# Performance work log

Hardware: AMD Instinct MI355X
Metric: run time of the kernel (lower is better)

Reference implementation:

```python
"""Hybrid decoder trunk: DEPTH layers of a Griffin-style parallel-branch hybrid block.

Per layer (pre-RMSNorm everywhere, plain residual adds):
  x += 0.5 * SwiGLU_1(rms(x))                                   (macaron half-step FFN)
  u  = rms(x); P = u @ W_in   (one combined projection, columns partitioned among
       pool groups | RG-LRU input | RG-LRU gelu gate | FoX q,k,v | FoX forget logits | merge gates)
  A  = multi-scale causal pooling (windows 2,4,8,16 per channel group) - x, per-group linear, scale
  B  = causal depthwise conv(4) -> RG-LRU scan, times gelu gate
  C  = forgetting attention (softmax + cumulative log-forget bias), 128-query blocks
  x += (sig(gA)*A@Ua + sig(gB)*B@Ub + sig(gC)*C@Uc) @ W_o      (per-channel sigmoid merge)
  x += CrossAttn(rms(x), rms(mem))                              (4 heads into 256 memory tokens)
  x += 0.5 * SwiGLU_2(rms(x))
Final RMSNorm.

Inputs: x (BATCH, SEQ, D_MODEL) f32, mem (BATCH, 256, D_MODEL) f32, per-layer weights stacked on a
leading DEPTH axis. Output: (BATCH, SEQ, D_MODEL).
"""
import jax, jax.numpy as jnp
from jax import lax

D_MODEL = 1024
BATCH = 2
SEQ = 8192
DEPTH = 2

N_MEM = 256
POOL_WINDOWS = (2, 4, 8, 16)
POOL_GROUPS = 4
POOL_W = D_MODEL // 2
POOL_GW = POOL_W // POOL_GROUPS
LRU_W = D_MODEL
LRU_HEADS = 8
LRU_HD = LRU_W // LRU_HEADS
CONV_W = 4
LRU_C = 8.0
FOX_HEADS = 8
FOX_HD = 64
FOX_W = FOX_HEADS * FOX_HD
Q_BLOCK = 128
X_HEADS = 4
X_HD = D_MODEL // X_HEADS
D_FF = ((8 * D_MODEL // 3 + 127) // 128) * 128
N_BRANCH = 3
EPS = 1e-6
IN_SIZES = (POOL_W, LRU_W, LRU_W, FOX_W, FOX_W, FOX_W, FOX_HEADS, N_BRANCH * D_MODEL)
IN_W = sum(IN_SIZES)


def rmsnorm(x, g):
    xf = x.astype(jnp.float32)
    y = xf * lax.rsqrt(jnp.mean(xf * xf, axis=-1, keepdims=True) + EPS)
    return (y * g.astype(jnp.float32)).astype(x.dtype)


def swiglu(h, w_in, w_out):
    a, b = jnp.split(h @ w_in, 2, axis=-1)
    return (jax.nn.silu(a) * b) @ w_out


def pool_mixer(xa, w_grp, scale):
    B, S, _ = xa.shape
    xf = xa.astype(jnp.float32)
    cs = jnp.pad(jnp.cumsum(xf, axis=1), ((0, 0), (1, 0), (0, 0)))
    pos = jnp.arange(1, S + 1, dtype=jnp.float32)
    outs = []
    for g, w in enumerate(POOL_WINDOWS):
        c = cs[:, :, g * POOL_GW:(g + 1) * POOL_GW]
        lo = jnp.pad(c[:, :S + 1 - w], ((0, 0), (w - 1, 0), (0, 0)))
        cnt = jnp.minimum(pos, float(w))[None, :, None]
        outs.append((c[:, 1:] - lo) / cnt)
    mean = jnp.concatenate(outs, axis=-1)
    d = (mean - xf).astype(xa.dtype).reshape(B, S, POOL_GROUPS, POOL_GW)
    y = jnp.einsum('bsgc,gcd->bsgd', d, w_grp).reshape(B, S, POOL_W)
    return y * scale


def causal_depthwise_conv(x, w, b):
    S = x.shape[1]
    xp = jnp.pad(x, ((0, 0), (CONV_W - 1, 0), (0, 0)))
    y = b
    for k in range(CONV_W):
        y = y + xp[:, k:k + S] * w[k]
    return y


def rglru(xb, w_a, b_a, w_x, b_x, lam):
    B, S, _ = xb.shape
    xh = xb.reshape(B, S, LRU_HEADS, LRU_HD)
    r = jax.nn.sigmoid(jnp.einsum('bshc,hcd->bshd', xh, w_a).reshape(B, S, LRU_W) + b_a)
    i = jax.nn.sigmoid(jnp.einsum('bshc,hcd->bshd', xh, w_x).reshape(B, S, LRU_W) + b_x)
    log_a = -LRU_C * r.astype(jnp.float32) * jax.nn.softplus(-lam.astype(jnp.float32))
    a = jnp.exp(log_a)
    mult = jnp.sqrt(-jnp.expm1(2.0 * log_a))
    u = mult * (i * xb).astype(jnp.float32)

    def combine(l, rr):
        a1, b1 = l
        a2, b2 = rr
        return a1 * a2, a2 * b1 + b2

    _, h = lax.associative_scan(combine, (a, u), axis=1)
    return h.astype(xb.dtype)


def forgetting_attention(q, k, v, logf):
    B, S, _ = q.shape
    nb = S // Q_BLOCK
    q = q.reshape(B, S, FOX_HEADS, FOX_HD).transpose(0, 2, 1, 3)
    k = k.reshape(B, S, FOX_HEADS, FOX_HD).transpose(0, 2, 1, 3)
    v = v.reshape(B, S, FOX_HEADS, FOX_HD).transpose(0, 2, 1, 3)
    c = jnp.cumsum(logf.astype(jnp.float32), axis=1).transpose(0, 2, 1)
    qb = q.reshape(B, FOX_HEADS, nb, Q_BLOCK, FOX_HD).transpose(2, 0, 1, 3, 4)
    cb = c.reshape(B, FOX_HEADS, nb, Q_BLOCK).transpose(2, 0, 1, 3)
    starts = jnp.arange(nb, dtype=jnp.int32) * Q_BLOCK
    kpos = jnp.arange(S, dtype=jnp.int32)
    scale = FOX_HD ** -0.5

    def block(args):
        qi, ci, start = args
        s = jnp.einsum('bhqd,bhkd->bhqk', qi, k).astype(jnp.float32) * scale
        s = s + ci[..., None] - c[:, :, None, :]
        qpos = start + jnp.arange(Q_BLOCK, dtype=jnp.int32)
        s = jnp.where(kpos[None, :] <= qpos[:, None], s, -jnp.inf)
        p = jax.nn.softmax(s, axis=-1).astype(v.dtype)
        return jnp.einsum('bhqk,bhkd->bhqd', p, v)

    o = lax.map(block, (qb, cb, starts))
    return o.transpose(1, 0, 3, 2, 4).reshape(B, S, FOX_W)


def memory_cross_attention(h, m, w_q, w_kv, w_o):
    B, S, _ = h.shape
    q = (h @ w_q).reshape(B, S, X_HEADS, X_HD)
    k, v = jnp.split(m @ w_kv, 2, axis=-1)
    k = k.reshape(B, -1, X_HEADS, X_HD)
    v = v.reshape(B, -1, X_HEADS, X_HD)
    s = jnp.einsum('bshd,bmhd->bhsm', q, k).astype(jnp.float32) * (X_HD ** -0.5)
    p = jax.nn.softmax(s, axis=-1).astype(v.dtype)
    o = jnp.einsum('bhsm,bmhd->bshd', p, v).reshape(B, S, D_MODEL)
    return o @ w_o


def setup_inputs(seed: int = 0) -> dict:
    key = jax.random.key(seed)
    ks = iter(jax.random.split(key, 64))
    f32 = jnp.float32

    def dense(shape, fan_in):
        return jax.random.normal(next(ks), shape, f32) * (fan_in ** -0.5)

    def gain(shape):
        return 1.0 + 0.02 * jax.random.normal(next(ks), shape, f32)

    def bias(shape, s=0.01):
        return s * jax.random.normal(next(ks), shape, f32)

    L, D = DEPTH, D_MODEL
    a0 = jax.random.uniform(next(ks), (L, LRU_W), f32, 0.9, 0.999)
    s0 = a0 ** (1.0 / LRU_C)
    lru_lambda = jnp.log(s0) - jnp.log1p(-s0)
    return {
        "x": jax.random.normal(next(ks), (BATCH, SEQ, D), f32),
        "mem": jax.random.normal(next(ks), (BATCH, N_MEM, D), f32),
        "g_ffn1": gain((L, D)),
        "w_ffn1_in": dense((L, D, 2 * D_FF), D),
        "w_ffn1_out": dense((L, D_FF, D), D_FF),
        "g_mix": gain((L, D)),
        "w_in": dense((L, D, IN_W), D),
        "b_f": 2.0 + 0.5 * jax.random.normal(next(ks), (L, FOX_HEADS), f32),
        "b_gate": bias((L, N_BRANCH * D)),
        "w_pool": dense((L, POOL_GROUPS, POOL_GW, POOL_GW), POOL_GW),
        "pool_scale": gain((L, POOL_W)),
        "w_up_a": dense((L, POOL_W, D), POOL_W),
        "conv_w": dense((L, CONV_W, LRU_W), CONV_W),
        "conv_b": bias((L, LRU_W)),
        "w_rg_a": dense((L, LRU_HEADS, LRU_HD, LRU_HD), LRU_HD),
        "b_rg_a": bias((L, LRU_W)),
        "w_rg_x": dense((L, LRU_HEADS, LRU_HD, LRU_HD), LRU_HD),
        "b_rg_x": bias((L, LRU_W)),
        "lru_lambda": lru_lambda,
        "w_up_b": dense((L, LRU_W, D), LRU_W),
        "w_up_c": dense((L, FOX_W, D), FOX_W),
        "w_o": dense((L, D, D), D),
        "g_cross": gain((L, D)),
        "g_mem": gain((L, D)),
        "w_xq": dense((L, D, D), D),
        "w_xkv": dense((L, D, 2 * D), D),
        "w_xo": dense((L, D, D), D),
        "g_ffn2": gain((L, D)),
        "w_ffn2_in": dense((L, D, 2 * D_FF), D),
        "w_ffn2_out": dense((L, D_FF, D), D_FF),
        "g_final": gain((D,)),
    }


def reference(x, mem, g_ffn1, w_ffn1_in, w_ffn1_out, g_mix, w_in, b_f, b_gate, w_pool, pool_scale,
              w_up_a, conv_w, conv_b, w_rg_a, b_rg_a, w_rg_x, b_rg_x, lru_lambda, w_up_b, w_up_c, w_o,
              g_cross, g_mem, w_xq, w_xkv, w_xo, g_ffn2, w_ffn2_in, w_ffn2_out, g_final):
    B, S, D = x.shape
    offs = []
    acc = 0
    for n in IN_SIZES[:-1]:
        acc += n
        offs.append(acc)
    for l in range(DEPTH):
        x = x + 0.5 * swiglu(rmsnorm(x, g_ffn1[l]), w_ffn1_in[l], w_ffn1_out[l])
        u = rmsnorm(x, g_mix[l])
        xa, xb, gb, q, k, v, fl, gl = jnp.split(u @ w_in[l], offs, axis=-1)
        y_a = pool_mixer(xa, w_pool[l], pool_scale[l]) @ w_up_a[l]
        xb = causal_depthwise_conv(xb, conv_w[l], conv_b[l])
        h_b = rglru(xb, w_rg_a[l], b_rg_a[l], w_rg_x[l], b_rg_x[l], lru_lambda[l])
        y_b = (h_b * jax.nn.gelu(gb)) @ w_up_b[l]
        logf = jax.nn.log_sigmoid((fl + b_f[l]).astype(jnp.float32))
        y_c = forgetting_attention(q, k, v, logf) @ w_up_c[l]
        g = jax.nn.sigmoid(gl + b_gate[l]).reshape(B, S, N_BRANCH, D)
        merged = g[:, :, 0] * y_a + g[:, :, 1] * y_b + g[:, :, 2] * y_c
        x = x + merged @ w_o[l]
        x = x + memory_cross_attention(rmsnorm(x, g_cross[l]), rmsnorm(mem, g_mem[l]),
                                       w_xq[l], w_xkv[l], w_xo[l])
        x = x + 0.5 * swiglu(rmsnorm(x, g_ffn2[l]), w_ffn2_in[l], w_ffn2_out[l])
    return rmsnorm(x, g_final)
```

## Files before the change

kernel.hip:

```cpp
#include <hip/hip_runtime.h>
#include <hip/hip_cooperative_groups.h>
#include <cstdio>
#include <cstdint>
namespace cg = cooperative_groups;
namespace pg8 {
#define PG8_LAS __attribute__((address_space(3)))
typedef unsigned short bf16_t;
typedef short bf16x8 __attribute__((ext_vector_type(8)));
typedef float f32x4 __attribute__((ext_vector_type(4)));
typedef unsigned u32x4 __attribute__((ext_vector_type(4)));
constexpr int BM = 256, BK = 64, HALF = 128, HTB = HALF * BK * 2  , STAGE_BYTES = 8 * HTB, NXCD = 8, WGM = 8;

__host__ __device__ __forceinline__ int lds_byte(int r, int c) { const int st = (r >> 4) * 2 + (c >> 5), rr = r & 15, cc = c & 31, ob = rr * 64 + cc * 2; return st * 1024 + (ob ^ (((ob >> 9) & 1) << 5)); }
__host__ __device__ __forceinline__ void stage_rc(int b, int& R, int& C) { const int st = b / 1024, sb = b % 1024, swz = sb ^ (((sb >> 9) & 1) << 5); R = (st >> 1) * 16 + swz / 64; C = (st & 1) * 32 + (swz % 64) / 2; }
__host__ __device__ __forceinline__ int perm32(int rho) { const int n = rho >> 4, i = rho & 15; return 8 * (i >> 2) + 4 * n + (i & 3); }

struct Unit { int pm, pn; };
struct Gemm { const bf16_t* A; const bf16_t* Bt; int M, N, K, lda, ldb, a_pn_off; };

struct StaticOrder {
    int nM, nN, nwg, G, c;
    __host__ __device__ __forceinline__ void init(int M, int N, int G_, int c_) { nM = M / BM; nN = N / BM; nwg = nM * nN; G = G_; c = c_; }
    __host__ __device__ __forceinline__ bool next(int i, Unit& u) const {
        const long L = (long)i * G + c; if (L >= nwg) return false;
        int wgid = (int)L; { const int q = nwg / NXCD, r = nwg % NXCD, xcd = wgid % NXCD, off = wgid / NXCD; wgid = (xcd < r ? xcd * (q + 1) : r * (q + 1) + (xcd - r) * q) + off; }
        const int nig = WGM * nN, gid = wgid / nig, fm = gid * WGM, gsz = (nM - fm) < WGM ? (nM - fm) : WGM;
        u.pm = fm + ((wgid % nig) % gsz); u.pn = (wgid % nig) / gsz; return true;
    }
    __device__ __forceinline__ void a_ready(const Unit&) const {}
    __device__ __forceinline__ void done(const Unit&) const {}
};

__device__ __forceinline__ unsigned cvt_pk_bf16(float lo, float hi) { unsigned r; asm volatile("v_cvt_pk_bf16_f32 %0, %1, %2" : "=v"(r) : "v"(lo), "v"(hi)); return r; }
__device__ __forceinline__ float bperm(float v, int srclane) { return __int_as_float(__builtin_amdgcn_ds_bpermute(srclane << 2, __float_as_int(v))); }
typedef float f32x2 __attribute__((ext_vector_type(2)));
typedef unsigned u32x2 __attribute__((ext_vector_type(2)));
__device__ __forceinline__ float fsig(float v) { return __builtin_amdgcn_rcpf(1.f + __expf(-v)); }
__device__ __forceinline__ float fsilu(float v) { return v * fsig(v); }
__device__ __forceinline__ float fgelu_tanh(float v) { return v * fsig(1.5957691216057308f * (v + 0.044715f * v * v * v)); }
__device__ __forceinline__ float bf_lo(unsigned w) { return __uint_as_float(w << 16); }
__device__ __forceinline__ float bf_hi(unsigned w) { return __uint_as_float(w & 0xffff0000u); }
__device__ __forceinline__ float rstd_of(const float* ss, int row) { const f32x4 a = *(const f32x4*)(ss + (size_t)row * 4); return rsqrtf(((a[0] + a[1]) + (a[2] + a[3])) * (1.0f / 1024.0f) + 1e-6f); }
__device__ __forceinline__ u32x4 pack8(const f32x4 v0, const f32x4 v1) { u32x4 w; w.x = cvt_pk_bf16(v0[0], v0[1]); w.y = cvt_pk_bf16(v0[2], v0[3]); w.z = cvt_pk_bf16(v1[0], v1[1]); w.w = cvt_pk_bf16(v1[2], v1[3]); return w; }

__device__ __forceinline__ void rstd8(const float* ss, int row0, float sc, float (&rs)[2][4]) {
    f32x4 pa[2][4];
#pragma unroll
    for (int ai = 0; ai < 2; ++ai)
#pragma unroll
        for (int m = 0; m < 4; ++m) pa[ai][m] = *(const f32x4*)(ss + (size_t)(row0 + ai * HALF + m * 16) * 4);
#pragma unroll
    for (int ai = 0; ai < 2; ++ai)
#pragma unroll
        for (int m = 0; m < 4; ++m) { const f32x4 a = pa[ai][m]; rs[ai][m] = rsqrtf(((a[0] + a[1]) + (a[2] + a[3])) * (1.0f / 1024.0f) + 1e-6f) * sc; }
    __builtin_amdgcn_sched_barrier(0);
}

struct OneUnit { int pm, pn;
    __device__ __forceinline__ bool next(int i, Unit& u) const { if (i) return false; u.pm = pm; u.pn = pn; return true; }
    __device__ __forceinline__ void a_ready(const Unit&) const {}
    __device__ __forceinline__ void done(const Unit&) const {} };

struct EpiSwiglu { static constexpr bool PERM = true, AFTER_DRAIN = false; bf16_t* H; const float* ss; int ldh;
    __device__ __forceinline__ void operator()(const f32x4 (&acc)[2][2][4][2], const Unit& u, int wr, int wc, int fr, int fq) const {
        const int row0 = u.pm * BM + wr * 64 + fr, col0 = u.pn * HALF + wc * 32 + 8 * fq; float rsv[2][4]; rstd8(ss, row0, 1.f, rsv);
#pragma unroll
        for (int ai = 0; ai < 2; ++ai)
#pragma unroll
            for (int m = 0; m < 4; ++m) { const int row = row0 + ai * HALF + m * 16; const float rs = rsv[ai][m];
                f32x4 o0, o1;
#pragma unroll
                for (int i = 0; i < 4; ++i) { o0[i] = fsilu(acc[ai][0][m][0][i] * rs) * (acc[ai][1][m][0][i] * rs); o1[i] = fsilu(acc[ai][0][m][1][i] * rs) * (acc[ai][1][m][1][i] * rs); }
                *(u32x4*)(H + (size_t)row * ldh + col0) = pack8(o0, o1); __builtin_amdgcn_sched_barrier(0); }
    }
};
struct EpiResid { static constexpr bool PERM = false, AFTER_DRAIN = true; float* x; bf16_t* xb; float* ss; float scale;
    __device__ __forceinline__ void fused(f32x4 (&acc)[2][2][4][2], const Unit& u, int wr, int wc, int fr, int fq, PG8_LAS unsigned char* lds, int wid, int lane) const {
        float scl = scale; asm volatile("" : "+v"(scl)); const int row0 = u.pm * BM + wr * 64 + fr, col0 = u.pn * BM + wc * 32 + 4 * fq;
        PG8_LAS float* P = (PG8_LAS float*)lds;
#pragma unroll
        for (int ai = 0; ai < 2; ++ai)
#pragma unroll
            for (int m = 0; m < 4; ++m) { const int row = row0 + ai * HALF + m * 16; float q = 0.f;
#pragma unroll
                for (int bj = 0; bj < 2; ++bj)
#pragma unroll
                    for (int n = 0; n < 2; ++n) { const size_t off = (size_t)row * 1024 + col0 + bj * HALF + n * 16;
                        f32x4 v = *(const f32x4*)(x + off) + acc[ai][bj][m][n] * scl; *(f32x4*)(x + off) = v;
                        u32x2 w; w.x = cvt_pk_bf16(v[0], v[1]); w.y = cvt_pk_bf16(v[2], v[3]); *(u32x2*)(xb + off) = w;
                        q += (v[0] * v[0] + v[1] * v[1]) + (v[2] * v[2] + v[3] * v[3]); }
// ... 37 lines not shown
#pragma unroll
                        for (int i = 0; i < 4; ++i) { v0[i] = fgelu_tanh(v0[i]); v1[i] = fgelu_tanh(v1[i]); } }
                    *(u32x4*)(dst + (size_t)row * ld + col0 + bj * HALF) = pack8(v0, v1); __builtin_amdgcn_sched_barrier(0); } }
    }
};
struct EpiGate { static constexpr bool PERM = true, AFTER_DRAIN = false; bf16_t* stash; const float* bg; const float* ss;
    __device__ __forceinline__ void operator()(const f32x4 (&acc)[2][2][4][2], const Unit& u, int wr, int wc, int fr, int fq) const {
        const int row0 = u.pm * BM + wr * 64 + fr, col0 = u.pn * BM + wc * 32 + 8 * fq; int tid_o = threadIdx.x; asm volatile("" : "+v"(tid_o)); const int tid = tid_o;
        f32x4 bv[2][2];
#pragma unroll
        for (int bj = 0; bj < 2; ++bj)
#pragma unroll
            for (int n = 0; n < 2; ++n) bv[bj][n] = *(const f32x4*)(bg + col0 + bj * HALF + 4 * n);
        float rsv[2][4]; rstd8(ss, row0, 1.f, rsv);
#pragma unroll
        for (int ai = 0; ai < 2; ++ai)
#pragma unroll
            for (int m = 0; m < 4; ++m) { const float rs = rsv[ai][m];
#pragma unroll
                for (int bj = 0; bj < 2; ++bj) { f32x4 v0 = acc[ai][bj][m][0] * rs + bv[bj][0], v1 = acc[ai][bj][m][1] * rs + bv[bj][1];
#pragma unroll
                    for (int i = 0; i < 4; ++i) { v0[i] = fsig(v0[i]); v1[i] = fsig(v1[i]); }
                    *(u32x4*)(stash + ((size_t)((ai * 4 + m) * 2 + bj) * 512 + tid) * 8) = pack8(v0, v1); __builtin_amdgcn_sched_barrier(0); } }
    }
};
struct EpiMerge { static constexpr bool PERM = true, AFTER_DRAIN = false; const bf16_t* stash; bf16_t* mg; int first;
    __device__ __forceinline__ void operator()(const f32x4 (&acc)[2][2][4][2], const Unit& u, int wr, int wc, int fr, int fq) const {
        const int row0 = u.pm * BM + wr * 64 + fr, col0 = u.pn * BM + wc * 32 + 8 * fq; int tid_o = threadIdx.x; asm volatile("" : "+v"(tid_o)); const int tid = tid_o;
#pragma unroll
        for (int ai = 0; ai < 2; ++ai) { u32x4 gw[4][2], ow[4][2];
#pragma unroll
            for (int m = 0; m < 4; ++m)
#pragma unroll
                for (int bj = 0; bj < 2; ++bj) { gw[m][bj] = *(const u32x4*)(stash + ((size_t)((ai * 4 + m) * 2 + bj) * 512 + tid) * 8);
                    ow[m][bj] = first ? (u32x4){0u, 0u, 0u, 0u} : *(const u32x4*)(mg + (size_t)(row0 + ai * HALF + m * 16) * 1024 + col0 + bj * HALF); }
            __builtin_amdgcn_sched_barrier(0);
#pragma unroll
            for (int m = 0; m < 4; ++m)
#pragma unroll
                for (int bj = 0; bj < 2; ++bj) { const u32x4 g = gw[m][bj], o = ow[m][bj]; f32x4 v0 = acc[ai][bj][m][0], v1 = acc[ai][bj][m][1];
                    v0[0] = v0[0] * bf_lo(g.x) + bf_lo(o.x); v0[1] = v0[1] * bf_hi(g.x) + bf_hi(o.x); v0[2] = v0[2] * bf_lo(g.y) + bf_lo(o.y); v0[3] = v0[3] * bf_hi(g.y) + bf_hi(o.y);
                    v1[0] = v1[0] * bf_lo(g.z) + bf_lo(o.z); v1[1] = v1[1] * bf_hi(g.z) + bf_hi(o.z); v1[2] = v1[2] * bf_lo(g.w) + bf_lo(o.w); v1[3] = v1[3] * bf_hi(g.w) + bf_hi(o.w);
                    *(u32x4*)(mg + (size_t)(row0 + ai * HALF + m * 16) * 1024 + col0 + bj * HALF) = pack8(v0, v1); }
            __builtin_amdgcn_sched_barrier(0); }
    }
};
struct EpiKV { static constexpr bool PERM = true, AFTER_DRAIN = false; bf16_t* kx; bf16_t* vt;
    __device__ __forceinline__ void operator()(const f32x4 (&acc)[2][2][4][2], const Unit& u, int wr, int wc, int fr, int fq) const {
        if (u.pn < 4) { const int row0 = u.pm * BM + wr * 64 + fr, col0 = u.pn * BM + wc * 32 + 8 * fq;
#pragma unroll
            for (int ai = 0; ai < 2; ++ai)
#pragma unroll
                for (int m = 0; m < 4; ++m)
#pragma unroll
                    for (int bj = 0; bj < 2; ++bj) *(u32x4*)(kx + (size_t)(row0 + ai * HALF + m * 16) * 1024 + col0 + bj * HALF) = pack8(acc[ai][bj][m][0], acc[ai][bj][m][1]);
        } else { const int h = u.pn - 4, b = u.pm; bf16_t* base = vt + (size_t)(b * 4 + h) * 65536;
#pragma unroll
            for (int ai = 0; ai < 2; ++ai)
#pragma unroll
                for (int m = 0; m < 4; ++m) { const int mr = ai * HALF + wr * 64 + m * 16 + fr;
#pragma unroll
                    for (int bj = 0; bj < 2; ++bj) { bf16_t* p = base + (size_t)(bj * HALF + wc * 32 + 8 * fq) * 256 + mr; asm volatile("" : "+v"(p));
#pragma unroll
                        for (int n = 0; n < 2; ++n)
#pragma unroll
                            for (int i = 0; i < 4; ++i) p[(4 * n + i) * 256] = (bf16_t)(cvt_pk_bf16(acc[ai][bj][m][n][i], 0.f) & 0xffffu);
                        __builtin_amdgcn_sched_barrier(0); } }
        }
// ... 369 lines not shown
#undef w1i
#undef w1o
#undef gm
#undef win
#undef wpool
#undef psc
#undef wua
#undef wra
#undef wrx
#undef wub
#undef wuc
#undef wo
#undef gc
#undef gmem
#undef wxq
#undef wxkv
#undef wxo
#undef g2
#undef w2i
#undef w2o
__device__ __forceinline__ void phase_fl(const bf16* xb, const float* wfl, const float* bfv, const float* ss, float* logf, int gw, int NGW, int lane) {
    for (int r = gw; r < M; r += NGW) {
        float acc[8];
#pragma unroll
        for (int h = 0; h < 8; ++h) acc[h] = 0.f;
#pragma unroll
        for (int j = 0; j < 2; ++j) { const int k0 = 8 * lane + 512 * j; const v4u xv = *(const v4u*)(xb + (size_t)r * D + k0);
            float xf[8]; xf[0] = __uint_as_float(xv.x << 16); xf[1] = __uint_as_float(xv.x & 0xffff0000u); xf[2] = __uint_as_float(xv.y << 16); xf[3] = __uint_as_float(xv.y & 0xffff0000u);
            xf[4] = __uint_as_float(xv.z << 16); xf[5] = __uint_as_float(xv.z & 0xffff0000u); xf[6] = __uint_as_float(xv.w << 16); xf[7] = __uint_as_float(xv.w & 0xffff0000u);
#pragma unroll
            for (int h = 0; h < 8; ++h) { const f32x4 w0 = *(const f32x4*)(wfl + h * 1024 + k0), w1 = *(const f32x4*)(wfl + h * 1024 + k0 + 4);
                acc[h] += (xf[0] * w0.x + xf[1] * w0.y) + (xf[2] * w0.z + xf[3] * w0.w) + (xf[4] * w1.x + xf[5] * w1.y) + (xf[6] * w1.z + xf[7] * w1.w); } }
        const float rs = pg8::rstd_of(ss, r);
#pragma unroll
        for (int h = 0; h < 8; ++h) { const float z = wave_sum(acc[h], lane) * rs + bfv[h]; const float ls = -(fmaxf(-z, 0.f) + flog1p(__expf(-fabsf(z)))); if (lane == h) logf[(size_t)r * 8 + h] = ls; }
    }
}
__device__ __forceinline__ void cumsum_bh(const float* logf, float* ctil, int bh, LAS float* red) {
    int tid_o = threadIdx.x; asm volatile("" : "+v"(tid_o)); const int tid = tid_o, lane = tid & 63, wid = tid >> 6;
    const int b = bh >> 3, h = bh & 7; const float* src = logf + ((size_t)b * SEQ + 16 * tid) * 8 + h; float v[16]; float s = 0.f;
#pragma unroll
    for (int i = 0; i < 16; ++i) { v[i] = src[(size_t)i * 8]; s += v[i]; }
    float incl = s;
#pragma unroll
    for (int o = 1; o < 64; o <<= 1) { const float t = bperm(incl, lane - o); if (lane >= o) incl += t; }
    if (lane == 63) red[wid] = incl;
    __syncthreads();
    float base = 0.f;
#pragma unroll
    for (int w = 0; w < 8; ++w) if (w < wid) base += red[w];
    float run = base + incl - s; float* dst = ctil + (size_t)bh * SEQ + 16 * tid;
#pragma unroll
    for (int i = 0; i < 16; ++i) { run += v[i]; dst[i] = run * 1.4426950408889634f; }
    __syncthreads();
}
__device__ __forceinline__ void unpk8(const v4u xv, float (&xf)[8]) { xf[0] = __uint_as_float(xv.x << 16); xf[1] = __uint_as_float(xv.x & 0xffff0000u); xf[2] = __uint_as_float(xv.y << 16); xf[3] = __uint_as_float(xv.y & 0xffff0000u);
    xf[4] = __uint_as_float(xv.z << 16); xf[5] = __uint_as_float(xv.z & 0xffff0000u); xf[6] = __uint_as_float(xv.w << 16); xf[7] = __uint_as_float(xv.w & 0xffff0000u); }
template <int W> __device__ __forceinline__ void pool_item(const bf16* xa, bf16* ya, int m0, int cgi) {
    const int t0 = m0 & (SEQ - 1); v4u rw[W + 7];
#pragma unroll
    for (int a = 0; a < W + 7; ++a) { const int tl = a - (W - 1); rw[a] = (t0 + tl >= 0) ? *(const v4u*)(xa + (size_t)(m0 + tl) * 512 + 8 * cgi) : (v4u){0u, 0u, 0u, 0u}; }
    float s[8];
#pragma unroll
    for (int i = 0; i < 8; ++i) s[i] = 0.f;
#pragma unroll
    for (int a = 0; a < W - 1; ++a) { float xf[8]; unpk8(rw[a], xf);
#pragma unroll
        for (int i = 0; i < 8; ++i) s[i] += xf[i]; }
// ... 12 lines not shown
    for (int idx = gtid; idx < (M / 8) * 64; idx += nthr) { const int c16 = idx & 15, rl = (idx >> 4) & 3, g = (idx >> 6) & 3, rh = idx >> 8; const int m0 = (rh * 4 + rl) * 8, cgi = g * 16 + c16;
        if (g == 0) pool_item<2>(xa, ya, m0, cgi); else if (g == 1) pool_item<4>(xa, ya, m0, cgi); else if (g == 2) pool_item<8>(xa, ya, m0, cgi); else pool_item<16>(xa, ya, m0, cgi); }
}
__device__ __forceinline__ int crow16(int r, int hi) { return (r & 3) + 8 * (r >> 2) + 4 * hi; }
template <bool FINAL>
__device__ __forceinline__ void lru_item(LAS unsigned char* lds, int b, int hp, int ck, const bf16* xl, bf16* gg, const float* cw, const float* cb, const bf16* WaT, const bf16* WxT,
                                         const float* ba, const float* bx, const float* lam, float* summ) {
    int tid_o = threadIdx.x; asm volatile("" : "+v"(tid_o)); const int tid = tid_o, lane = tid & 63, wid = tid >> 6, r32 = lane & 31, hi = lane >> 5;
    const int t0 = ck * 128; const size_t m0 = (size_t)b * SEQ + t0; const int ch0 = hp * 256;
    constexpr int XP = 264;
    LAS bf16* xc = (LAS bf16*)lds; LAS float* h0s = (LAS float*)(lds + 128 * XP * 2);
    {
        const int cgi = tid & 31, tq = tid >> 5, c = ch0 + 8 * cgi;
        float w[4][8], bb[8];
#pragma unroll
        for (int k = 0; k < 4; ++k) { const f32x4 a = *(const f32x4*)(cw + k * 1024 + c), d = *(const f32x4*)(cw + k * 1024 + c + 4); w[k][0] = a.x; w[k][1] = a.y; w[k][2] = a.z; w[k][3] = a.w; w[k][4] = d.x; w[k][5] = d.y; w[k][6] = d.z; w[k][7] = d.w; }
        { const f32x4 a = *(const f32x4*)(cb + c), d = *(const f32x4*)(cb + c + 4); bb[0] = a.x; bb[1] = a.y; bb[2] = a.z; bb[3] = a.w; bb[4] = d.x; bb[5] = d.y; bb[6] = d.z; bb[7] = d.w; }
        v4u rw[11];
#pragma unroll
        for (int i = 0; i < 11; ++i) { const int tl = tq * 8 - 3 + i; rw[i] = (t0 + tl >= 0) ? *(const v4u*)(xl + (size_t)((long)m0 + tl) * 1024 + c) : (v4u){0u, 0u, 0u, 0u}; }
#pragma unroll
        for (int o = 0; o < 8; ++o) { float y[8];
#pragma unroll
            for (int j = 0; j < 8; ++j) y[j] = bb[j];
#pragma unroll
            for (int k = 0; k < 4; ++k) { const v4u xv = rw[o + k];
                y[0] += w[k][0] * __uint_as_float(xv.x << 16); y[1] += w[k][1] * __uint_as_float(xv.x & 0xffff0000u); y[2] += w[k][2] * __uint_as_float(xv.y << 16); y[3] += w[k][3] * __uint_as_float(xv.y & 0xffff0000u);
                y[4] += w[k][4] * __uint_as_float(xv.z << 16); y[5] += w[k][5] * __uint_as_float(xv.z & 0xffff0000u); y[6] += w[k][6] * __uint_as_float(xv.w << 16); y[7] += w[k][7] * __uint_as_float(xv.w & 0xffff0000u); }
            v4u ov; ov.x = pk2(y[0], y[1]); ov.y = pk2(y[2], y[3]); ov.z = pk2(y[4], y[5]); ov.w = pk2(y[6], y[7]);
            *(LAS v4u*)(xc + (tq * 8 + o) * XP + 8 * cgi) = ov; }
    }
    if (FINAL && tid < 256) {
        const float* sp = summ + ((size_t)b * 64 * 1024 + ch0 + tid) * 2; float h = 0.f;
#pragma unroll 8
        for (int c2 = 0; c2 < ck; ++c2) { const float2 v = *(const float2*)(sp + (size_t)c2 * 2048); h = v.x * h + v.y; }
        h0s[tid] = h;
    }
    __syncthreads();
    const int hh = wid >> 2, s = wid & 3, chl = 128 * hh + 32 * s + r32, ch = ch0 + chl, head = 2 * hp + hh;
    const float bav = ba[ch], bxv = bx[ch]; const float nl = -lam[ch]; const float sp8 = 8.f * (fmaxf(nl, 0.f) + flog1p(__expf(-fabsf(nl))));
    bf16x8 fa[8], fx[8];
#pragma unroll
    for (int ks = 0; ks < 8; ++ks) { fa[ks] = *(const bf16x8*)(WaT + (size_t)head * 16384 + (32 * s + r32) * 128 + 16 * ks + 8 * hi); fx[ks] = *(const bf16x8*)(WxT + (size_t)head * 16384 + (32 * s + r32) * 128 + 16 * ks + 8 * hi); }
    float hrun = FINAL ? h0s[chl] : 0.f, Arun = 1.f;
    for (int mb = 0; mb < 4; ++mb) {
        f32x16 accA = {0.f, 0.f, 0.f, 0.f, 0.f, 0.f, 0.f, 0.f, 0.f, 0.f, 0.f, 0.f, 0.f, 0.f, 0.f, 0.f}, accX = accA;
#pragma unroll
        for (int ks = 0; ks < 8; ++ks) { const bf16x8 af = *(const LAS bf16x8*)(xc + (32 * mb + r32) * XP + 128 * hh + 16 * ks + 8 * hi);
            accA = __builtin_amdgcn_mfma_f32_32x32x16_bf16(af, fa[ks], accA, 0, 0, 0); accX = __builtin_amdgcn_mfma_f32_32x32x16_bf16(af, fx[ks], accX, 0, 0, 0); }
        float a[16], u[16];
#pragma unroll
        for (int r = 0; r < 16; ++r) { const int tok = 32 * mb + crow16(r, hi); const float xcv = bf2f(xc[tok * XP + chl]);
            const float rg = pg8::fsig(accA[r] + bav), la = -rg * sp8, av = __expf(la), mult = sqrtf(fmaxf(1.f - av * av, 0.f)), ig = pg8::fsig(accX[r] + bxv);
            a[r] = av; u[r] = mult * ig * xcv; }
        float As[4], Hs[4], Ap[4], Hp[4], hin[4];
#pragma unroll
        for (int g = 0; g < 4; ++g) { float Aq = 1.f, Hq = 0.f;
#pragma unroll
            for (int i = 0; i < 4; ++i) { Hq = a[4 * g + i] * Hq + u[4 * g + i]; Aq *= a[4 * g + i]; }
            As[g] = Aq; Hs[g] = Hq; Ap[g] = bperm(Aq, lane ^ 32); Hp[g] = bperm(Hq, lane ^ 32); }
#pragma unroll
        for (int g = 0; g < 4; ++g) { const float A0 = hi ? Ap[g] : As[g], H0 = hi ? Hp[g] : Hs[g], A1 = hi ? As[g] : Ap[g], H1 = hi ? Hs[g] : Hp[g];
            const float hA = hrun, hB = A0 * hA + H0; hrun = A1 * hB + H1; Arun *= A0 * A1; hin[g] = hi ? hB : hA; }
        if (FINAL) {
#pragma unroll
            for (int g = 0; g < 4; ++g) { float hc = hin[g];
#pragma unroll
                for (int i = 0; i < 4; ++i) { const int r = 4 * g + i; hc = a[r] * hc + u[r]; bf16* p = gg + (m0 + 32 * mb + crow16(r, hi)) * 1024 + ch; *p = (bf16)f2bf(hc * bf2f(*p)); } }
        }
    }
    if (!FINAL && hi == 0) { float* sp = summ + (((size_t)b * 64 + ck) * 1024 + ch) * 2; sp[0] = Arun; sp[1] = hrun; }
    __syncthreads();
}
__device__ __forceinline__ void phase_final(float* x, const float* g, int gw, int NGW, int lane) {
    for (int r = gw; r < M; r += NGW) { f32x4* xr = (f32x4*)(x + (size_t)r * D) + lane; f32x4 v[4]; float s = 0.f;
#pragma unroll
        for (int j = 0; j < 4; ++j) { v[j] = xr[64 * j]; s += (v[j].x * v[j].x + v[j].y * v[j].y) + (v[j].z * v[j].z + v[j].w * v[j].w); }
        const float rs = rsqrtf(wave_sum(s, lane) * (1.f / D) + 1e-6f);
#pragma unroll
        for (int j = 0; j < 4; ++j) { const f32x4 gv = *((const f32x4*)g + lane + 64 * j); xr[64 * j] = (f32x4){v[j].x * rs * gv.x, v[j].y * rs * gv.y, v[j].z * rs * gv.z, v[j].w * rs * gv.w}; } }
}
__device__ __forceinline__ void phase_kmax(const bf16* K, float* kpart, int gw, int NGW, int lane) {
    float m0 = 0.f, m1 = 0.f;
#pragma unroll 8
    for (int r = gw; r < M; r += NGW) { const v4u w = *(const v4u*)(K + (size_t)r * 512 + 8 * lane);
        const float a0 = __uint_as_float(w.x << 16), a1 = __uint_as_float(w.x & 0xffff0000u), a2 = __uint_as_float(w.y << 16), a3 = __uint_as_float(w.y & 0xffff0000u);
        const float a4 = __uint_as_float(w.z << 16), a5 = __uint_as_float(w.z & 0xffff0000u), a6 = __uint_as_float(w.w << 16), a7 = __uint_as_float(w.w & 0xffff0000u);
        float s = (a0 * a0 + a1 * a1) + (a2 * a2 + a3 * a3) + (a4 * a4 + a5 * a5) + (a6 * a6 + a7 * a7);
        s += bperm(s, lane ^ 1); s += bperm(s, lane ^ 2); s += bperm(s, lane ^ 4);
        if (r < SEQ) m0 = fmaxf(m0, s); else m1 = fmaxf(m1, s); }
    if ((lane & 7) == 0) { kpart[((size_t)gw * 2 + 0) * 8 + (lane >> 3)] = m0; kpart[((size_t)gw * 2 + 1) * 8 + (lane >> 3)] = m1; }
}
constexpr float FOX_C2 = 0.125f * 1.4426950408889634f;
constexpr float FOX_SKIP = 64.f;
constexpr int FOX_KP = 72;
constexpr int FOX_BUF = 2 * 64 * FOX_KP * 2 + 256;
__device__ __forceinline__ void fox_unit(LAS unsigned char* lds, int b, int h, int qb, const bf16* Q, const bf16* K, const bf16* V, bf16* O, const float* ct, const float* kpart, int nparts) {
    int tid_o = threadIdx.x; asm volatile("" : "+v"(tid_o)); const int tid = tid_o, lane = tid & 63, wid = tid >> 6, r32 = lane & 31, hi = lane >> 5;
    const size_t rowbase = (size_t)b * SEQ; const int q0 = qb * 256, NT = 4 * qb + 4;
    const bf16* Qw = Q + (rowbase + q0 + wid * 32 + r32) * 512 + h * 64;
    bf16x8 qr[4];
// ... 129 lines not shown
          pg8::EpiKV E{(bf16*)(ws + WS_KX), (bf16*)(ws + WS_VT)};
          pg8::gemm_phase<pg8::EpiKV, pg8::StaticOrder, true, true>(lds, g, S, E); }
        GSYNC();
        { pg8::Gemm g{HB, (const bf16*)(ws + WS_W1OUT), M, D, DFF, DFF, DFF, 0}; pg8::StaticOrder S; S.init(M, D, G, bx); pg8::Unit u_;
          pg8::EpiResid E{X, XB, ss1, 0.5f};
          for (int i_ = 0; S.next(i_, u_); ++i_) { const pg8::OneUnit O1{u_.pm, u_.pn}; pg8::gemm_phase<pg8::EpiResid, pg8::OneUnit, false, true>(lds, g, O1, E); } }
        GSYNC();
        { pg8::Gemm g{XB, (const bf16*)(ws + WS_WIN), M, 4096, D, D, D, 0}; pg8::StaticOrder S; S.init(M, 4096, G, bx);
          pg8::EpiWin E{(bf16*)(ws + WS_XA), (bf16*)(ws + WS_XL), (bf16*)(ws + WS_GG), (bf16*)(ws + WS_Q), (bf16*)(ws + WS_K), (bf16*)(ws + WS_V), ss1, FOX_C2};
          pg8::gemm_phase<pg8::EpiWin, pg8::StaticOrder, true, true>(lds, g, S, E); }
        phase_fl(XB, (const float*)(ws + WS_WFL), tab_in(TB, 7) + l * 8, ss1, (float*)(ws + WS_LOGF), gw, NGW, lane);
        GSYNC();
        if (vcu < 16) cumsum_bh((const float*)(ws + WS_LOGF), (float*)(ws + WS_CTIL), vcu, (LAS float*)lds);
        for (int it = vcu; it < 512; it += G)
            lru_item<false>(lds, it >> 8, (it >> 6) & 3, it & 63, (const bf16*)(ws + WS_XL), (bf16*)(ws + WS_GG), tab_in(TB, 12) + (size_t)l * 4 * D, tab_in(TB, 13) + l * D, (const bf16*)(ws + WS_WAT), (const bf16*)(ws + WS_WXT),
                            tab_in(TB, 15) + l * D, tab_in(TB, 17) + l * D, tab_in(TB, 18) + l * D, (float*)(ws + WS_SUMM));
        phase_pool((const bf16*)(ws + WS_XA), (bf16*)(ws + WS_YA), vcu * NTHR + tid, G * NTHR);
        phase_kmax((const bf16*)(ws + WS_K), (float*)(ws + WS_KPART), gw, NGW, lane);
        GSYNC();
        for (int it = vcu; it < 512; it += G)
            lru_item<true>(lds, it >> 8, (it >> 6) & 3, it & 63, (const bf16*)(ws + WS_XL), (bf16*)(ws + WS_GG), tab_in(TB, 12) + (size_t)l * 4 * D, tab_in(TB, 13) + l * D, (const bf16*)(ws + WS_WAT), (const bf16*)(ws + WS_WXT),
                           tab_in(TB, 15) + l * D, tab_in(TB, 17) + l * D, tab_in(TB, 18) + l * D, (float*)(ws + WS_SUMM));
        for (int p = vcu; p < 256; p += G) { const int bh = p >> 4, s = p & 15;
            fox_unit(lds, bh >> 3, bh & 7, s, (const bf16*)(ws + WS_Q), (const bf16*)(ws + WS_K), (const bf16*)(ws + WS_V), (bf16*)(ws + WS_YC), (const float*)(ws + WS_CTIL) + (size_t)bh * SEQ, (const float*)(ws + WS_KPART), NGW);
            fox_unit(lds, bh >> 3, bh & 7, 31 - s, (const bf16*)(ws + WS_Q), (const bf16*)(ws + WS_K), (const bf16*)(ws + WS_V), (bf16*)(ws + WS_YC), (const float*)(ws + WS_CTIL) + (size_t)bh * SEQ, (const float*)(ws + WS_KPART), NGW); }
        GSYNC();
        { pg8::StaticOrder S; S.init(M, D, G, bx); pg8::Unit u;
          bf16* stash = (bf16*)(ws + WS_STASH) + (size_t)bx * 65536; bf16* mg = (bf16*)(ws + WS_MG);
          for (int i = 0; S.next(i, u); ++i) { const pg8::OneUnit O1{u.pm, u.pn};
#pragma unroll 1
              for (int br = 0; br < 3; ++br) {
                  { pg8::Gemm g{XB, (const bf16*)(ws + WS_WG) + (size_t)br * D * D, M, D, D, D, D, 0}; pg8::EpiGate E{stash, tab_in(TB, 8) + (size_t)l * 3 * D + br * D, ss1};
                    pg8::gemm_phase<pg8::EpiGate, pg8::OneUnit, true, true>(lds, g, O1, E); }
                  asm volatile("s_waitcnt vmcnt(0)" ::: "memory"); __builtin_amdgcn_fence(__ATOMIC_ACQUIRE, "agent"); __syncthreads();
                  const bf16* Ab = br == 0 ? (const bf16*)(ws + WS_YA) : br == 1 ? (const bf16*)(ws + WS_GG) : (const bf16*)(ws + WS_YC);
                  const bf16* Ub = br == 0 ? (const bf16*)(ws + WS_UA) : br == 1 ? (const bf16*)(ws + WS_UB) : (const bf16*)(ws + WS_UC);
                  const int Kb = br == 1 ? 1024 : 512;
                  { pg8::Gemm g{Ab, Ub, M, D, Kb, Kb, Kb, 0}; pg8::EpiMerge E{stash, mg, br == 0 ? 1 : 0};
                    pg8::gemm_phase<pg8::EpiMerge, pg8::OneUnit, true, true>(lds, g, O1, E); }
                  asm volatile("s_waitcnt vmcnt(0)" ::: "memory"); __builtin_amdgcn_fence(__ATOMIC_ACQUIRE, "agent"); __syncthreads();
              } } }
        GSYNC();
        { pg8::Gemm g{(const bf16*)(ws + WS_MG), (const bf16*)(ws + WS_WO), M, D, D, D, D, 0}; pg8::StaticOrder S; S.init(M, D, G, bx); pg8::Unit u_;
          pg8::EpiResid E{X, XB, ss2, 1.0f};
          for (int i_ = 0; S.next(i_, u_); ++i_) { const pg8::OneUnit O1{u_.pm, u_.pn}; pg8::gemm_phase<pg8::EpiResid, pg8::OneUnit, false, true>(lds, g, O1, E); } }
        GSYNC();
        { bf16* pb = (bf16*)(ws + WS_PBUF) + (size_t)bx * 65536; const pg8::OneUnit O1{0, 0};
          for (int uid = vcu; uid < 256; uid += G) { const int rt = uid >> 2, h = uid & 3, b = rt >> 5;
              int KX = 256; asm volatile("" : "+s"(KX));
              bf16* qo = (bf16*)(ws + WS_QX) + (size_t)rt * 256 * D + h * 256; bf16* qs = (bf16*)(ws + WS_Q) + (size_t)bx * 65536;
              { pg8::Gemm g{XB + (size_t)rt * 256 * D, (const bf16*)(ws + WS_WXQ) + (size_t)h * 256 * D, 256, 256, D, D, D, 0}; pg8::EpiRs E{qs, 256, ss2 + (size_t)rt * 256 * 4, C2X};
                pg8::gemm_phase<pg8::EpiRs, pg8::OneUnit, true, true>(lds, g, O1, E); }
              asm volatile("s_waitcnt vmcnt(0)" ::: "memory"); __builtin_amdgcn_fence(__ATOMIC_ACQUIRE, "agent"); __syncthreads();
              { pg8::Gemm g{qs, (const bf16*)(ws + WS_KX) + (size_t)b * 256 * D + h * 256, 256, 256, KX, 256, D, 0}; pg8::EpiSoftmaxP E{pb};
                pg8::gemm_phase<pg8::EpiSoftmaxP, pg8::OneUnit, false, true>(lds, g, O1, E); }
              asm volatile("s_waitcnt vmcnt(0)" ::: "memory"); __builtin_amdgcn_fence(__ATOMIC_ACQUIRE, "agent"); __syncthreads();
              { pg8::Gemm g{pb, (const bf16*)(ws + WS_VT) + (size_t)(b * 4 + h) * 65536, 256, 256, KX, 256, 256, 0}; pg8::EpiRs E{qo, D, nullptr, 1.0f};
                pg8::gemm_phase<pg8::EpiRs, pg8::OneUnit, true, true>(lds, g, O1, E); }
              asm volatile("s_waitcnt vmcnt(0)" ::: "memory"); __syncthreads();
          } }
        GSYNC();
        { pg8::Gemm g{(const bf16*)(ws + WS_QX), (const bf16*)(ws + WS_WXO), M, D, D, D, D, 0}; pg8::StaticOrder S; S.init(M, D, G, bx); pg8::Unit u_;
          pg8::EpiResid E{X, XB, ss3, 1.0f};
          for (int i_ = 0; S.next(i_, u_); ++i_) { const pg8::OneUnit O1{u_.pm, u_.pn}; pg8::gemm_phase<pg8::EpiResid, pg8::OneUnit, false, true>(lds, g, O1, E); } }
        GSYNC();
        { pg8::Gemm g{XB, (const bf16*)(ws + WS_W2IN), M, 2 * DFF, D, D, D, 0}; pg8::StaticOrder S; S.init(M, 2 * DFF, G, bx);
          pg8::EpiSwiglu E{HB, ss3, DFF};
          pg8::gemm_phase<pg8::EpiSwiglu, pg8::StaticOrder, true, true>(lds, g, S, E); }
        GSYNC();
        { pg8::Gemm g{HB, (const bf16*)(ws + WS_W2OUT), M, D, DFF, DFF, DFF, 0}; pg8::StaticOrder S; S.init(M, D, G, bx); pg8::Unit u_;
          pg8::EpiResid E{X, XB, ss4, 0.5f};
          for (int i_ = 0; S.next(i_, u_); ++i_) { const pg8::OneUnit O1{u_.pm, u_.pn}; pg8::gemm_phase<pg8::EpiResid, pg8::OneUnit, false, true>(lds, g, O1, E); } }
        GSYNC();
    }
    phase_final(X, tab_in(TB, 30), gw, NGW, lane);
#undef GSYNC
}

extern "C" void kernel_launch(void* const* d_in, const int* in_sizes, int n_in, void* d_out, int out_size, void* d_ws, size_t ws_size, hipStream_t stream) {
    static int grid = 0;
    if (grid == 0) {
        if (n_in != 31 || out_size != M * D || ws_size < WS_END) { fprintf(stderr, "kernel_launch: unexpected problem (n_in %d, out %d, ws %zu)\n", n_in, out_size, ws_size); grid = -1; return; }
        int dev = 0, cus = 0, per_cu = 0;
        (void)hipGetDevice(&dev); (void)hipDeviceGetAttribute(&cus, hipDeviceAttributeMultiprocessorCount, dev);
        if (hipFuncSetAttribute((const void*)hybrid_fwd, hipFuncAttributeMaxDynamicSharedMemorySize, LDS_BYTES) != hipSuccess) { fprintf(stderr, "kernel_launch: hipFuncSetAttribute failed\n"); grid = -1; return; }
        if (hipOccupancyMaxActiveBlocksPerMultiprocessor(&per_cu, (const void*)hybrid_fwd, NTHR, LDS_BYTES) != hipSuccess || per_cu < 1) per_cu = 1;
        (void)hipGetLastError();
        grid = cus * (per_cu > 1 ? 1 : per_cu);
        if (grid > 256) grid = 256;
    }
    if (grid < 0) return;
    (void)hipMemsetAsync((char*)d_ws + WS_SS, 0, CTL_ZERO_BYTES, stream);
// ... 8 lines not shown
```

Baseline: 3.137 ms.

## Drop agent acquire fences, use sc1 loads, restructure reductions and gate scan IO

Replaces the per-step agent-scope acquire fences between chained per-workgroup GEMMs with plain waits. The merge epilogue's stash and accumulator reads now use sc1 global loads with explicit waits, and the cross-attention loop keeps only one fence before the next unit. Separately, the forget-logit reduction becomes a butterfly transpose-reduce instead of eight full wave sums, the LRU carry scan batches its loads 16 at a time, and the gelu-gate gather and scatter move out of the inner recurrence. Dropping the fences relies on sc1 loads or L2 coherence for correctness, which is a memory-ordering risk.

```diff
diff --git a/kernel.hip b/kernel.hip
--- a/kernel.hip
+++ b/kernel.hip
@@ -56,6 +56,9 @@
     __builtin_amdgcn_sched_barrier(0);
 }
 
+__device__ __forceinline__ u32x4 ld16_sc1(const void* p) { u32x4 v; asm volatile("global_load_dwordx4 %0, %1, off sc1" : "=v"(v) : "v"(p) : "memory"); return v; }
+#define PG8_LDWAIT(v) asm volatile("s_waitcnt vmcnt(0)" : "+v"(v))
+
 struct OneUnit { int pm, pn;
     __device__ __forceinline__ bool next(int i, Unit& u) const { if (i) return false; u.pm = pm; u.pn = pn; return true; }
     __device__ __forceinline__ void a_ready(const Unit&) const {}
@@ -159,8 +162,12 @@
 #pragma unroll
             for (int m = 0; m < 4; ++m)
 #pragma unroll
-                for (int bj = 0; bj < 2; ++bj) { gw[m][bj] = *(const u32x4*)(stash + ((size_t)((ai * 4 + m) * 2 + bj) * 512 + tid) * 8);
-                    ow[m][bj] = first ? (u32x4){0u, 0u, 0u, 0u} : *(const u32x4*)(mg + (size_t)(row0 + ai * HALF + m * 16) * 1024 + col0 + bj * HALF); }
+                for (int bj = 0; bj < 2; ++bj) { gw[m][bj] = ld16_sc1(stash + ((size_t)((ai * 4 + m) * 2 + bj) * 512 + tid) * 8);
+                    ow[m][bj] = first ? (u32x4){0u, 0u, 0u, 0u} : ld16_sc1(mg + (size_t)(row0 + ai * HALF + m * 16) * 1024 + col0 + bj * HALF); }
+#pragma unroll
+            for (int m = 0; m < 4; ++m)
+#pragma unroll
+                for (int bj = 0; bj < 2; ++bj) { PG8_LDWAIT(gw[m][bj]); if (!first) PG8_LDWAIT(ow[m][bj]); }
             __builtin_amdgcn_sched_barrier(0);
 #pragma unroll
             for (int m = 0; m < 4; ++m)
@@ -596,8 +603,16 @@
             for (int h = 0; h < 8; ++h) { const f32x4 w0 = *(const f32x4*)(wfl + h * 1024 + k0), w1 = *(const f32x4*)(wfl + h * 1024 + k0 + 4);
                 acc[h] += (xf[0] * w0.x + xf[1] * w0.y) + (xf[2] * w0.z + xf[3] * w0.w) + (xf[4] * w1.x + xf[5] * w1.y) + (xf[6] * w1.z + xf[7] * w1.w); } }
         const float rs = pg8::rstd_of(ss, r);
-#pragma unroll
-        for (int h = 0; h < 8; ++h) { const float z = wave_sum(acc[h], lane) * rs + bfv[h]; const float ls = -(fmaxf(-z, 0.f) + flog1p(__expf(-fabsf(z)))); if (lane == h) logf[(size_t)r * 8 + h] = ls; }
+        float v4[4], v2[2], v1;
+        { const bool up = (lane & 32) != 0;
+#pragma unroll
+          for (int i = 0; i < 4; ++i) { const float mine = up ? acc[4 + i] : acc[i], other = up ? acc[i] : acc[4 + i]; v4[i] = mine + bperm(other, lane ^ 32); } }
+        { const bool up = (lane & 16) != 0;
+#pragma unroll
+          for (int i = 0; i < 2; ++i) { const float mine = up ? v4[2 + i] : v4[i], other = up ? v4[i] : v4[2 + i]; v2[i] = mine + bperm(other, lane ^ 16); } }
+        { const bool up = (lane & 8) != 0; const float mine = up ? v2[1] : v2[0], other = up ? v2[0] : v2[1]; v1 = mine + bperm(other, lane ^ 8); }
+        v1 += bperm(v1, lane ^ 4); v1 += bperm(v1, lane ^ 2); v1 += bperm(v1, lane ^ 1);
+        { const int h = ((lane >> 5) & 1) * 4 + ((lane >> 4) & 1) * 2 + ((lane >> 3) & 1); const float z = v1 * rs + bfv[h]; const float ls = -(fmaxf(-z, 0.f) + flog1p(__expf(-fabsf(z)))); if ((lane & 7) == 0) logf[(size_t)r * 8 + h] = ls; }
     }
 }
 __device__ __forceinline__ void cumsum_bh(const float* logf, float* ctil, int bh, LAS float* red) {
@@ -676,8 +691,11 @@
     }
     if (FINAL && tid < 256) {
         const float* sp = summ + ((size_t)b * 64 * 1024 + ch0 + tid) * 2; float h = 0.f;
-#pragma unroll 8
-        for (int c2 = 0; c2 < ck; ++c2) { const float2 v = *(const float2*)(sp + (size_t)c2 * 2048); h = v.x * h + v.y; }
+        for (int c0 = 0; c0 < ck; c0 += 16) { float2 v[16];
+#pragma unroll
+            for (int j = 0; j < 16; ++j) v[j] = (c0 + j < ck) ? *(const float2*)(sp + (size_t)(c0 + j) * 2048) : make_float2(1.f, 0.f);
+#pragma unroll
+            for (int j = 0; j < 16; ++j) h = v[j].x * h + v[j].y; }
         h0s[tid] = h;
     }
     __syncthreads();
@@ -688,6 +706,10 @@
     for (int ks = 0; ks < 8; ++ks) { fa[ks] = *(const bf16x8*)(WaT + (size_t)head * 16384 + (32 * s + r32) * 128 + 16 * ks + 8 * hi); fx[ks] = *(const bf16x8*)(WxT + (size_t)head * 16384 + (32 * s + r32) * 128 + 16 * ks + 8 * hi); }
     float hrun = FINAL ? h0s[chl] : 0.f, Arun = 1.f;
     for (int mb = 0; mb < 4; ++mb) {
+        unsigned short gv[16];
+        if (FINAL) {
+#pragma unroll
+            for (int r = 0; r < 16; ++r) gv[r] = gg[(m0 + 32 * mb + crow16(r, hi)) * 1024 + ch]; }
         f32x16 accA = {0.f, 0.f, 0.f, 0.f, 0.f, 0.f, 0.f, 0.f, 0.f, 0.f, 0.f, 0.f, 0.f, 0.f, 0.f, 0.f}, accX = accA;
 #pragma unroll
         for (int ks = 0; ks < 8; ++ks) { const bf16x8 af = *(const LAS bf16x8*)(xc + (32 * mb + r32) * XP + 128 * hh + 16 * ks + 8 * hi);
@@ -710,7 +732,9 @@
 #pragma unroll
             for (int g = 0; g < 4; ++g) { float hc = hin[g];
 #pragma unroll
-                for (int i = 0; i < 4; ++i) { const int r = 4 * g + i; hc = a[r] * hc + u[r]; bf16* p = gg + (m0 + 32 * mb + crow16(r, hi)) * 1024 + ch; *p = (bf16)f2bf(hc * bf2f(*p)); } }
+                for (int i = 0; i < 4; ++i) { const int r = 4 * g + i; hc = a[r] * hc + u[r]; gv[r] = (unsigned short)f2bf(hc * bf2f(gv[r])); } }
+#pragma unroll
+            for (int r = 0; r < 16; ++r) gg[(m0 + 32 * mb + crow16(r, hi)) * 1024 + ch] = gv[r];
         }
     }
     if (!FINAL && hi == 0) { float* sp = summ + (((size_t)b * 64 + ck) * 1024 + ch) * 2; sp[0] = Arun; sp[1] = hrun; }
@@ -906,13 +930,13 @@
               for (int br = 0; br < 3; ++br) {
                   { pg8::Gemm g{XB, (const bf16*)(ws + WS_WG) + (size_t)br * D * D, M, D, D, D, D, 0}; pg8::EpiGate E{stash, tab_in(TB, 8) + (size_t)l * 3 * D + br * D, ss1};
                     pg8::gemm_phase<pg8::EpiGate, pg8::OneUnit, true, true>(lds, g, O1, E); }
-                  asm volatile("s_waitcnt vmcnt(0)" ::: "memory"); __builtin_amdgcn_fence(__ATOMIC_ACQUIRE, "agent"); __syncthreads();
+                  asm volatile("s_waitcnt vmcnt(0)" ::: "memory"); __syncthreads();
                   const bf16* Ab = br == 0 ? (const bf16*)(ws + WS_YA) : br == 1 ? (const bf16*)(ws + WS_GG) : (const bf16*)(ws + WS_YC);
                   const bf16* Ub = br == 0 ? (const bf16*)(ws + WS_UA) : br == 1 ? (const bf16*)(ws + WS_UB) : (const bf16*)(ws + WS_UC);
                   const int Kb = br == 1 ? 1024 : 512;
                   { pg8::Gemm g{Ab, Ub, M, D, Kb, Kb, Kb, 0}; pg8::EpiMerge E{stash, mg, br == 0 ? 1 : 0};
                     pg8::gemm_phase<pg8::EpiMerge, pg8::OneUnit, true, true>(lds, g, O1, E); }
-                  asm volatile("s_waitcnt vmcnt(0)" ::: "memory"); __builtin_amdgcn_fence(__ATOMIC_ACQUIRE, "agent"); __syncthreads();
+                  asm volatile("s_waitcnt vmcnt(0)" ::: "memory"); __syncthreads();
               } } }
         GSYNC();
         { pg8::Gemm g{(const bf16*)(ws + WS_MG), (const bf16*)(ws + WS_WO), M, D, D, D, D, 0}; pg8::StaticOrder S; S.init(M, D, G, bx); pg8::Unit u_;
@@ -925,13 +949,13 @@
               bf16* qo = (bf16*)(ws + WS_QX) + (size_t)rt * 256 * D + h * 256; bf16* qs = (bf16*)(ws + WS_Q) + (size_t)bx * 65536;
               { pg8::Gemm g{XB + (size_t)rt * 256 * D, (const bf16*)(ws + WS_WXQ) + (size_t)h * 256 * D, 256, 256, D, D, D, 0}; pg8::EpiRs E{qs, 256, ss2 + (size_t)rt * 256 * 4, C2X};
                 pg8::gemm_phase<pg8::EpiRs, pg8::OneUnit, true, true>(lds, g, O1, E); }
-              asm volatile("s_waitcnt vmcnt(0)" ::: "memory"); __builtin_amdgcn_fence(__ATOMIC_ACQUIRE, "agent"); __syncthreads();
+              asm volatile("s_waitcnt vmcnt(0)" ::: "memory"); __syncthreads();
               { pg8::Gemm g{qs, (const bf16*)(ws + WS_KX) + (size_t)b * 256 * D + h * 256, 256, 256, KX, 256, D, 0}; pg8::EpiSoftmaxP E{pb};
                 pg8::gemm_phase<pg8::EpiSoftmaxP, pg8::OneUnit, false, true>(lds, g, O1, E); }
-              asm volatile("s_waitcnt vmcnt(0)" ::: "memory"); __builtin_amdgcn_fence(__ATOMIC_ACQUIRE, "agent"); __syncthreads();
+              asm volatile("s_waitcnt vmcnt(0)" ::: "memory"); __syncthreads();
               { pg8::Gemm g{pb, (const bf16*)(ws + WS_VT) + (size_t)(b * 4 + h) * 65536, 256, 256, KX, 256, 256, 0}; pg8::EpiRs E{qo, D, nullptr, 1.0f};
                 pg8::gemm_phase<pg8::EpiRs, pg8::OneUnit, true, true>(lds, g, O1, E); }
-              asm volatile("s_waitcnt vmcnt(0)" ::: "memory"); __syncthreads();
+              asm volatile("s_waitcnt vmcnt(0)" ::: "memory"); if (uid + G < 256) __builtin_amdgcn_fence(__ATOMIC_ACQUIRE, "agent"); __syncthreads();
           } }
         GSYNC();
         { pg8::Gemm g{(const bf16*)(ws + WS_QX), (const bf16*)(ws + WS_WXO), M, D, D, D, D, 0}; pg8::StaticOrder S; S.init(M, D, G, bx); pg8::Unit u_;
```

Result: faster. 2.859 ms (-8.9%).
